# Performance work log

Hardware: AMD Instinct MI355X
Metric: run time of the kernel (lower is better)

The kernel has to match this reference:

```python
"""Hybrid autoregressive decoder trunk: DEPTH layers of parallel head groups
(differential attention | short gated convolution | RWKV-7 time mixing) sharing one
RMSNorm, one combined input projection and one output projection, followed by a
squared-ReLU MLP, then a final RMSNorm.

Inputs:  x (BATCH, SEQ, D_MODEL) float32, per-layer parameters stacked on a leading DEPTH axis.
Output:  (BATCH, SEQ, D_MODEL)
"""
import math
import jax, jax.numpy as jnp
from jax import lax
import numpy as np

D_MODEL = 1024
BATCH = 8
SEQ = 4096
DEPTH = 2

HEAD_DIM = 64
ATT_HEADS = 6
CONV_GROUPS = 4
RWKV_HEADS = 6
ATT_W = ATT_HEADS * HEAD_DIM
CONV_W = CONV_GROUPS * HEAD_DIM
RWKV_W = RWKV_HEADS * HEAD_DIM
D_MIX = ATT_W + CONV_W + RWKV_W
DIFF_HALF = HEAD_DIM // 2
CONV_K = 3
DECAY_LORA = 64
ICLR_LORA = 64
GATE_LORA = 128
RWKV_SPLITS = (RWKV_W, RWKV_W, RWKV_W, DECAY_LORA, ICLR_LORA, GATE_LORA)
RWKV_COLS = 3 * RWKV_W + DECAY_LORA + ICLR_LORA + GATE_LORA
N_IN = 3 * ATT_W + 3 * CONV_W + RWKV_COLS
D_FF = 4 * D_MODEL
Q_BLOCK = 128
NORM_EPS = 1e-6
GN_EPS = 64e-5


def _split_points(sizes):
    return [int(s) for s in np.cumsum(sizes)[:-1]]


def rms_norm(x, g):
    xf = x.astype(jnp.float32)
    y = xf * lax.rsqrt(jnp.mean(xf * xf, axis=-1, keepdims=True) + NORM_EPS)
    return (y * g.astype(jnp.float32)).astype(x.dtype)


def diff_attention(q, k, v, lam, subln_g, lambda_init):
    '''Causal NoPE differential attention. q,k,v: (B,S,ATT_W) -> (B,S,ATT_W).'''
    bsz, seq, _ = q.shape
    nb = seq // Q_BLOCK
    q = q.astype(jnp.float32).reshape(bsz, seq, ATT_HEADS, 2, DIFF_HALF).transpose(3, 0, 2, 1, 4)
    k = k.astype(jnp.float32).reshape(bsz, seq, ATT_HEADS, 2, DIFF_HALF).transpose(3, 0, 2, 1, 4)
    v = v.astype(jnp.float32).reshape(bsz, seq, ATT_HEADS, HEAD_DIM).transpose(0, 2, 1, 3)
    q_blocks = q.reshape(2, bsz, ATT_HEADS, nb, Q_BLOCK, DIFF_HALF).transpose(3, 0, 1, 2, 4, 5)
    key_pos = jnp.arange(seq)
    lam = lam.astype(jnp.float32)
    scale = DIFF_HALF ** -0.5

    def one_block(args):
        q_blk, blk = args
        q_pos = blk * Q_BLOCK + jnp.arange(Q_BLOCK)
        causal = key_pos[None, :] <= q_pos[:, None]
        s = jnp.einsum('nbhqd,nbhkd->nbhqk', q_blk, k) * scale
        p = jax.nn.softmax(jnp.where(causal, s, -jnp.inf), axis=-1)
        return jnp.einsum('bhqk,bhkd->bhqd', p[0] - lam * p[1], v)

    o = lax.map(one_block, (q_blocks, jnp.arange(nb)))
    o = o.transpose(1, 0, 3, 2, 4).reshape(bsz, seq, ATT_HEADS, HEAD_DIM)
    o = o * lax.rsqrt(jnp.mean(o * o, axis=-1, keepdims=True) + NORM_EPS)
    o = o * subln_g.astype(jnp.float32) * (1.0 - lambda_init)
    return o.reshape(bsz, seq, ATT_W)


def short_conv(b, c, u, conv_w):
    '''y = B * causal_depthwise_conv3(C * u); conv_w (CONV_K, CONV_W), taps oldest -> current.'''
    seq = u.shape[1]
    z = c * u
    zp = jnp.pad(z, ((0, 0), (CONV_K - 1, 0), (0, 0)))
    y = sum(conv_w[j] * zp[:, j:j + seq] for j in range(CONV_K))
    return b * y


def rwkv7_time_mix(p, shift_mu, w0, w_up, a0, a_up, g_up, k_k, k_a, r_k, lnx_g, lnx_b):
    '''RWKV-7 time mixing on projected columns p: (B,S,RWKV_COLS) -> (B,S,RWKV_W).'''
    f32 = jnp.float32
    bsz, seq, _ = p.shape
    p = p.astype(f32)
    p_prev = jnp.pad(p, ((0, 0), (1, 0), (0, 0)))[:, :seq]
    z = p + shift_mu.astype(f32) * (p_prev - p)
    r, k, v, w_dn, a_dn, g_dn = jnp.split(z, _split_points(RWKV_SPLITS), axis=-1)
    w = w0.astype(f32) + jnp.tanh(w_dn) @ w_up.astype(f32)
    decay = jnp.exp(-jnp.exp(-jax.nn.softplus(-w) - 0.5))
    a = jax.nn.sigmoid(a0.astype(f32) + a_dn @ a_up.astype(f32))
    g = jax.nn.sigmoid(g_dn) @ g_up.astype(f32)
    kk = k * k_k.astype(f32)
    k = k * (1.0 + (a - 1.0) * k_a.astype(f32))
    heads = lambda t: t.reshape(bsz, seq, RWKV_HEADS, HEAD_DIM)
    r, decay, k, v, kk, a = [heads(t) for t in (r, decay, k, v, kk, a)]
    kk = kk / jnp.maximum(jnp.sqrt(jnp.sum(kk * kk, axis=-1, keepdims=True)), 1e-12)

    def step(state, inp):
        r_t, w_t, k_t, v_t, kk_t, a_t = inp
        sa = jnp.einsum('bhvk,bhk->bhv', state, -kk_t)
        state = (state * w_t[:, :, None, :]
                 + sa[..., None] * (kk_t * a_t)[:, :, None, :]
                 + v_t[..., None] * k_t[:, :, None, :])
        y_t = jnp.einsum('bhvk,bhk->bhv', state, r_t)
        return state, y_t

    xs = tuple(t.transpose(1, 0, 2, 3) for t in (r, decay, k, v, kk, a))
    state0 = jnp.zeros((bsz, RWKV_HEADS, HEAD_DIM, HEAD_DIM), f32)
    _, y = lax.scan(step, state0, xs)
    y = y.transpose(1, 0, 2, 3)
    mu = jnp.mean(y, axis=-1, keepdims=True)
    var = jnp.mean(jnp.square(y - mu), axis=-1, keepdims=True)
    yn = (y - mu) * lax.rsqrt(var + GN_EPS)
    yn = yn * lnx_g.astype(f32).reshape(RWKV_HEADS, HEAD_DIM) + lnx_b.astype(f32).reshape(RWKV_HEADS, HEAD_DIM)
    bonus = jnp.sum(r * k * r_k.astype(f32), axis=-1, keepdims=True) * v
    return (yn + bonus).reshape(bsz, seq, RWKV_W) * g


def setup_inputs(seed: int = 0) -> dict:
    key = jax.random.key(seed)
    ks = iter(jax.random.split(key, 32))
    f32 = jnp.float32
    nrm = lambda shape, scale: jax.random.normal(next(ks), shape, f32) * scale
    uni = lambda shape: jax.random.uniform(next(ks), shape, f32)
    L = DEPTH
    return {
        'x': nrm((BATCH, SEQ, D_MODEL), 1.0),
        'norm_mix_g': 1.0 + nrm((L, D_MODEL), 0.02),
        'w_in': nrm((L, D_MODEL, N_IN), D_MODEL ** -0.5),
        'lam_q1': nrm((L, DIFF_HALF), 0.1),
        'lam_k1': nrm((L, DIFF_HALF), 0.1),
        'lam_q2': nrm((L, DIFF_HALF), 0.1),
        'lam_k2': nrm((L, DIFF_HALF), 0.1),
        'subln_g': 1.0 + nrm((L, HEAD_DIM), 0.02),
        'conv_w': nrm((L, CONV_K, CONV_W), CONV_K ** -0.5),
        'shift_mu': uni((L, RWKV_COLS)),
        'rwkv_w0': -6.0 + 5.0 * uni((L, RWKV_W)),
        'rwkv_w_up': nrm((L, DECAY_LORA, RWKV_W), 0.1 * DECAY_LORA ** -0.5),
        'rwkv_a0': nrm((L, RWKV_W), 0.1),
        'rwkv_a_up': nrm((L, ICLR_LORA, RWKV_W), 0.5 * ICLR_LORA ** -0.5),
        'rwkv_g_up': nrm((L, GATE_LORA, RWKV_W), GATE_LORA ** -0.5),
        'rwkv_k_k': 0.85 + nrm((L, RWKV_W), 0.02),
        'rwkv_k_a': 1.0 + nrm((L, RWKV_W), 0.02),
        'rwkv_r_k': nrm((L, RWKV_HEADS, HEAD_DIM), 0.1),
        'lnx_g': 1.0 + nrm((L, RWKV_W), 0.02),
        'lnx_b': nrm((L, RWKV_W), 0.02),
        'w_out': nrm((L, D_MIX, D_MODEL), D_MIX ** -0.5),
        'norm_mlp_g': 1.0 + nrm((L, D_MODEL), 0.02),
        'w_mlp_up': nrm((L, D_MODEL, D_FF), D_MODEL ** -0.5),
        'w_mlp_down': nrm((L, D_FF, D_MODEL), D_FF ** -0.5),
        'final_norm_g': 1.0 + nrm((D_MODEL,), 0.02),
    }


def reference(x, norm_mix_g, w_in, lam_q1, lam_k1, lam_q2, lam_k2, subln_g, conv_w,
              shift_mu, rwkv_w0, rwkv_w_up, rwkv_a0, rwkv_a_up, rwkv_g_up, rwkv_k_k,
              rwkv_k_a, rwkv_r_k, lnx_g, lnx_b, w_out, norm_mlp_g, w_mlp_up, w_mlp_down,
              final_norm_g):
    f32 = jnp.float32
    for l in range(DEPTH):
        h = rms_norm(x, norm_mix_g[l])
        proj = h @ w_in[l]
        p_att, p_conv, p_rwkv = jnp.split(proj, [3 * ATT_W, 3 * ATT_W + 3 * CONV_W], axis=-1)

        q, k, v = jnp.split(p_att, 3, axis=-1)
        lambda_init = 0.8 - 0.6 * math.exp(-0.3 * l)
        lam = (jnp.exp(jnp.sum(lam_q1[l].astype(f32) * lam_k1[l].astype(f32)))
               - jnp.exp(jnp.sum(lam_q2[l].astype(f32) * lam_k2[l].astype(f32)))
               + lambda_init)
        o_att = diff_attention(q, k, v, lam, subln_g[l], lambda_init)

        b_gate, c_gate, u = jnp.split(p_conv, 3, axis=-1)
        o_conv = short_conv(b_gate, c_gate, u, conv_w[l])

        o_rwkv = rwkv7_time_mix(p_rwkv, shift_mu[l], rwkv_w0[l], rwkv_w_up[l], rwkv_a0[l],
                                rwkv_a_up[l], rwkv_g_up[l], rwkv_k_k[l], rwkv_k_a[l],
                                rwkv_r_k[l], lnx_g[l], lnx_b[l])

        mixed = jnp.concatenate([o_att.astype(x.dtype), o_conv.astype(x.dtype),
                                 o_rwkv.astype(x.dtype)], axis=-1)
        x = x + mixed @ w_out[l]

        h = rms_norm(x, norm_mlp_g[l])
        x = x + jnp.square(jax.nn.relu(h @ w_mlp_up[l])) @ w_mlp_down[l]
    return rms_norm(x, final_norm_g)
```

## Files before the change

### kernel.hip

```cpp
#include <hip/hip_runtime.h>
#include <hip/hip_cooperative_groups.h>
#include <hip/hip_bf16.h>
#include <cstdio>
#include <cstdint>
#include <cmath>
namespace pg8 {
#define PG8_LAS __attribute__((address_space(3)))
typedef unsigned short bf16_t;
typedef short bf16x8 __attribute__((ext_vector_type(8)));
typedef float f32x4 __attribute__((ext_vector_type(4)));
typedef unsigned u32x4 __attribute__((ext_vector_type(4)));
constexpr int BM = 256, BK = 64, HALF = 128, HTB = HALF * BK * 2  , STAGE_BYTES = 8 * HTB, NXCD = 8, WGM = 8;

__host__ __device__ __forceinline__ int lds_byte(int r, int c) { const int st = (r >> 4) * 2 + (c >> 5), rr = r & 15, cc = c & 31, ob = rr * 64 + cc * 2; return st * 1024 + (ob ^ (((ob >> 9) & 1) << 5)); }
__host__ __device__ __forceinline__ void stage_rc(int b, int& R, int& C) { const int st = b / 1024, sb = b % 1024, swz = sb ^ (((sb >> 9) & 1) << 5); R = (st >> 1) * 16 + swz / 64; C = (st & 1) * 32 + (swz % 64) / 2; }
__host__ __device__ __forceinline__ int perm32(int rho) { const int n = rho >> 4, i = rho & 15; return 8 * (i >> 2) + 4 * n + (i & 3); }

struct Unit { int pm, pn; };
struct Gemm { const bf16_t* A; const bf16_t* Bt; int M, N, K; };

struct StaticOrder {
    int nM, nN, nwg, G, c;
    __host__ __device__ void init(int M, int N, int G_, int c_) { nM = M / BM; nN = N / BM; nwg = nM * nN; G = G_; c = c_; }
    __host__ __device__ bool next(int i, Unit& u) const {
// ... 416 lines not shown
constexpr int DMODEL = 1024, SEQ = 4096, M = 32768, NIN = 3328, FF = 4096;
constexpr int RW = 384, RCOLS = 1408, ROFF = 1920, COFF = 1152;
constexpr float NORM_EPS = 1e-6f, GN_EPS = 64e-5f;
constexpr size_t MiB = 1u << 20;
constexpr size_t WS_CTL = 0, CTL_ZERO_BYTES = 65536;
constexpr int CW_BAR = 4096;
constexpr size_t WS_WIN = 1 * MiB, WS_WOUT = 14 * MiB, WS_WUP = 18 * MiB, WS_WDN = 34 * MiB, WS_LORA = 50 * MiB;
constexpr size_t WS_XB = 51 * MiB, WS_PROJ = 115 * MiB, WS_MIX = 323 * MiB, WS_S = 387 * MiB, WS_END = 507 * MiB;
constexpr size_t WS_HID = 115 * MiB;
constexpr size_t SARR = (size_t)M * RW;
constexpr int LORA_L = 384 * 64 * 2 + 384 * 128;
constexpr int LDS_BYTES = 147456, MISC_OFF = 131072;
constexpr int SCAN_WGS = 96, ATT_ITEMS = 768;

#ifndef PROBE
#define PROBE 0
#endif
struct Args { const float* in[25]; float* out; unsigned char* ws; int i0, i1; };

DI float wave_sum(float v) {
#pragma unroll
    for (int o = 1; o < 64; o <<= 1) v += __shfl_xor(v, o);
    return v;
}
DI unsigned f2bf(float f) { unsigned u = __builtin_bit_cast(unsigned, f); return (u + 0x7fffu + ((u >> 16) & 1u)) >> 16; }
DI unsigned pk2(float lo, float hi) { return f2bf(lo) | (f2bf(hi) << 16); }
DI float bflo(unsigned w) { return __uint_as_float(w << 16); }
DI float bfhi(unsigned w) { return __uint_as_float(w & 0xffff0000u); }
DI float bf1(const bf16* p) { return __uint_as_float(((unsigned)*p) << 16); }
DI void unpack8(v4u w, float* f) { f[0] = bflo(w.x); f[1] = bfhi(w.x); f[2] = bflo(w.y); f[3] = bfhi(w.y); f[4] = bflo(w.z); f[5] = bfhi(w.z); f[6] = bflo(w.w); f[7] = bfhi(w.w); }
DI v4u pack8(const float* f) { v4u o; o.x = pk2(f[0], f[1]); o.y = pk2(f[2], f[3]); o.z = pk2(f[4], f[5]); o.w = pk2(f[6], f[7]); return o; }
DI float sigmoidf_(float x) { return 1.f / (1.f + __expf(-x)); }
DI float tanhf_(float x) { const float e = __expf(2.f * x); return 1.f - 2.f / (e + 1.f); }
template <int CTRL> DI float dpp_add(float x) { return x + __int_as_float(__builtin_amdgcn_update_dpp(0, __float_as_int(x), CTRL, 0xf, 0xf, true)); }
DI float red16(float x) { x = dpp_add<0xB1>(x); x = dpp_add<0x4E>(x); x = dpp_add<0x141>(x); x = dpp_add<0x140>(x); return x; }

#define XB_TMO      128
#define XB_XCNT(j)  (256  + 64 * (j))
#define XB_XSUB(j)  (1280 + 64 * (j))
#define XB_XGEN(j)  (2304 + 64 * (j))
#define XB_TOP      3328
#define XB_TOPGEN   3392
#define XCD_BAR_WORDS 3456
#define XB_SPIN_CAP (1u << 18)

__device__ __forceinline__ unsigned xb_ld(unsigned* p)              { return __hip_atomic_load(p, __ATOMIC_RELAXED, __HIP_MEMORY_SCOPE_AGENT); }
__device__ __forceinline__ unsigned xb_add(unsigned* p, unsigned v) { return __hip_atomic_fetch_add(p, v, __ATOMIC_RELAXED, __HIP_MEMORY_SCOPE_AGENT); }
__device__ __forceinline__ unsigned xb_xcc_id() { return (unsigned)__builtin_amdgcn_s_getreg((3 << 11) | 20) & 0xFu; }
#define XB_SPIN(cond, bar) do { unsigned _sp = 0; while (cond) { __builtin_amdgcn_s_sleep(1); \
    if ((++_sp & 255u) == 0u) { if (xb_ld(&(bar)[XB_TMO])) break; if (_sp > XB_SPIN_CAP) { atomicAdd(&(bar)[XB_TMO], 1u); break; } } } } while (0)

struct XcdBarrier {
    unsigned* bar; unsigned x;
    volatile LAS unsigned* st;
};

__device__ __forceinline__ XcdBarrier xcd_barrier_post(unsigned* bar, volatile LAS unsigned* st) {
    XcdBarrier b; b.bar = bar; b.x = xb_xcc_id(); b.st = st;
    if (threadIdx.x == 0) (void)xb_add(&bar[XB_XCNT(b.x)], 1u);
    return b;
}
__device__ __forceinline__ void xcd_barrier_complete(unsigned* bar, unsigned x, unsigned& nloc, unsigned& nx) {
    const unsigned G = gridDim.x * gridDim.y * gridDim.z;
    unsigned sum, cnt, mine, sp = 0u;
    for (;;) {
        sum = 0u; cnt = 0u; mine = 0u;
#pragma unroll
        for (unsigned j = 0; j < 16; ++j) { const unsigned c = xb_ld(&bar[XB_XCNT(j)]); sum += c; cnt += (c > 0u) ? 1u : 0u; mine = (j == x) ? c : mine; }
        if (sum == G) break;
        __builtin_amdgcn_s_sleep(1);
        if ((++sp & 255u) == 0u) { if (xb_ld(&bar[XB_TMO])) break; if (sp > XB_SPIN_CAP) { atomicAdd(&bar[XB_TMO], 1u); break; } }
    }
    nloc = mine > 0u ? mine : 1u; nx = cnt > 0u ? cnt : 1u;
}

__device__ __forceinline__ void xcd_barrier(const XcdBarrier& b) {
    asm volatile("s_waitcnt vmcnt(0)" ::: "memory");
    __syncthreads();
    if (threadIdx.x == 0) {
        unsigned* bar = b.bar;
        __builtin_amdgcn_s_waitcnt(0);
        unsigned nloc = b.st[0], nx = b.st[1];
        if (nloc == 0u) { xcd_barrier_complete(bar, b.x, nloc, nx); b.st[0] = nloc; b.st[1] = nx; }
        const unsigned old = xb_add(&bar[XB_XSUB(b.x)], 1u);
        const unsigned gen = old / nloc;
        if (old + 1u == (gen + 1u) * nloc) {
            __builtin_amdgcn_fence(__ATOMIC_RELEASE, "agent");
            asm volatile("s_waitcnt vmcnt(0)" ::: "memory");
            const unsigned og = xb_add(&bar[XB_TOP], 1u);
            const unsigned tg = og / nx;
            if (og + 1u == (tg + 1u) * nx) xb_add(&bar[XB_TOPGEN], 1u);
            else XB_SPIN(xb_ld(&bar[XB_TOPGEN]) == tg, bar);
            __builtin_amdgcn_fence(__ATOMIC_ACQUIRE, "agent");
            xb_add(&bar[XB_XGEN(b.x)], 1u);
            asm volatile("s_waitcnt vmcnt(0)" ::: "memory");
        } else {
            XB_SPIN(xb_ld(&bar[XB_XGEN(b.x)]) == gen, bar);
            __builtin_amdgcn_fence(__ATOMIC_ACQUIRE, "agent");
            asm volatile("s_waitcnt vmcnt(0)" ::: "memory");
        }
    }
    __syncthreads();
}


struct Frame {
    LAS unsigned char* lds;
    int tid, lane, wave, G, gw, NGW;
    const float* const* in;
    float* out; unsigned char* ws;
};
DI const float* INP(const Frame& F, int k) { asm volatile("" : "+s"(k)); return F.in[k]; }
#define F_WIN  ((bf16*)(F.ws + WS_WIN))
#define F_WOUT ((bf16*)(F.ws + WS_WOUT))
#define F_WUP  ((bf16*)(F.ws + WS_WUP))
#define F_WDN  ((bf16*)(F.ws + WS_WDN))
#define F_LORA ((bf16*)(F.ws + WS_LORA))
#define F_XB   ((bf16*)(F.ws + WS_XB))
#define F_PROJ ((bf16*)(F.ws + WS_PROJ))
#define F_MIX  ((bf16*)(F.ws + WS_MIX))
#define F_HID  ((bf16*)(F.ws + WS_HID))
#define F_S_r  ((bf16*)(F.ws + WS_XB))
#define F_S_ld ((bf16*)(F.ws + WS_XB) + SARR)
#define F_S_k  ((bf16*)(F.ws + WS_S))
#define F_S_v  ((bf16*)(F.ws + WS_S) + SARR)
#define F_S_n  ((bf16*)(F.ws + WS_S) + 2 * SARR)
#define F_S_b  ((bf16*)(F.ws + WS_S) + 3 * SARR)
#define F_S_g  ((bf16*)(F.ws + WS_S) + 4 * SARR)
#define F_ctl  ((unsigned*)(F.ws + WS_CTL))

DI void transpose_item(const float* W, int K, int N, bf16* WT, LAS float* scr, int item, int lane, const float* gk, float cs, int csn) {
    const int nblk = N / 32, kb = item / nblk, nb = item % nblk, k0 = 64 * kb, n0 = 32 * nb;
    const float colscale = (n0 + (lane & 31) < csn) ? cs : 1.f;
#pragma unroll 8
    for (int i = 0; i < 32; ++i) { const int kk = 2 * i + (lane >> 5); float v = W[(size_t)(k0 + kk) * N + n0 + (lane & 31)]; if (gk) v *= gk[k0 + kk]; scr[kk * 33 + (lane & 31)] = v * colscale; }
    asm volatile("s_waitcnt lgkmcnt(0)" ::: "memory");
    const int c = lane & 7;
#pragma unroll
    for (int j = 0; j < 4; ++j) { const int n = (lane >> 3) + 8 * j; const LAS float* s = scr + (8 * c) * 33 + n;
        v4u o; o.x = pk2(s[0 * 33], s[1 * 33]); o.y = pk2(s[2 * 33], s[3 * 33]); o.z = pk2(s[4 * 33], s[5 * 33]); o.w = pk2(s[6 * 33], s[7 * 33]);
        *(v4u*)(WT + (size_t)(n0 + n) * K + k0 + 8 * c) = o; }
    asm volatile("s_waitcnt lgkmcnt(0)" ::: "memory");
}
DI Frame refresh(const Frame& F0) { Frame F = F0; int t = threadIdx.x; asm volatile("" : "+v"(t)); int bxx = blockIdx.x; asm volatile("" : "+s"(bxx)); F.tid = t; F.lane = t & 63; F.wave = __builtin_amdgcn_readfirstlane(t >> 6); F.gw = bxx * NWAVES + F.wave; return F; }
DI void prologue(const Frame& F0) { Frame F = refresh(F0);
    LAS float* scr = (LAS float*)(F.lds + F.wave * 16384);
    constexpr int I_IN = 16 * 104, I_OUT = 16 * 32, I_UP = 16 * 128, I_DN = 64 * 32, I_LW = 12, I_LG = 24;
    constexpr int PER = I_IN + I_OUT + I_UP + I_DN + 2 * I_LW + I_LG;
    constexpr float C2 = 0.17677669529663687f * 1.4426950408889634f;
    for (int it = F.gw; it < 2 * PER; it += F.NGW) {
        const int l = it / PER; int r = it % PER;
        if (r < I_IN) { transpose_item(INP(F, 2) + (size_t)l * DMODEL * NIN, DMODEL, NIN, F_WIN + (size_t)l * NIN * DMODEL, scr, r, F.lane, INP(F, 1) + l * DMODEL, C2, 384); continue; } r -= I_IN;
        if (r < I_OUT) { transpose_item(INP(F, 20) + (size_t)l * DMODEL * DMODEL, DMODEL, DMODEL, F_WOUT + (size_t)l * DMODEL * DMODEL, scr, r, F.lane, nullptr, 1.f, 0); continue; } r -= I_OUT;
        if (r < I_UP) { transpose_item(INP(F, 22) + (size_t)l * DMODEL * FF, DMODEL, FF, F_WUP + (size_t)l * FF * DMODEL, scr, r, F.lane, INP(F, 21) + l * DMODEL, 1.f, 0); continue; } r -= I_UP;
        if (r < I_DN) { transpose_item(INP(F, 23) + (size_t)l * FF * DMODEL, FF, DMODEL, F_WDN + (size_t)l * DMODEL * FF, scr, r, F.lane, nullptr, 1.f, 0); continue; } r -= I_DN;
        bf16* L = F_LORA + (size_t)l * LORA_L;
        if (r < I_LW) { transpose_item(INP(F, 11) + (size_t)l * 64 * RW, 64, RW, L, scr, r, F.lane, nullptr, 1.f, 0); continue; } r -= I_LW;
        if (r < I_LW) { transpose_item(INP(F, 13) + (size_t)l * 64 * RW, 64, RW, L + RW * 64, scr, r, F.lane, nullptr, 1.f, 0); continue; } r -= I_LW;
        transpose_item(INP(F, 14) + (size_t)l * 128 * RW, 128, RW, L + 2 * RW * 64, scr, r, F.lane, nullptr, 1.f, 0);
    }
}
DI void rms_rows_bf16(const Frame& F0, const float* src, bf16* dst) { Frame F = refresh(F0);
    for (int m = F.gw; m < M; m += F.NGW) {
        const f32x4* xr = (const f32x4*)(src + (size_t)m * DMODEL) + F.lane;
        f32x4 v[4]; float s2 = 0.f;
#pragma unroll
        for (int j = 0; j < 4; ++j) { v[j] = xr[64 * j]; s2 += (v[j].x * v[j].x + v[j].y * v[j].y) + (v[j].z * v[j].z + v[j].w * v[j].w); }
        const float rstd = 1.f / sqrtf(wave_sum(s2) * (1.f / DMODEL) + NORM_EPS);
        v2u* o8 = (v2u*)(dst + (size_t)m * DMODEL) + F.lane;
#pragma unroll
        for (int j = 0; j < 4; ++j) { v2u w; w.x = pk2(v[j].x * rstd, v[j].y * rstd); w.y = pk2(v[j].z * rstd, v[j].w * rstd); o8[64 * j] = w; }
    }
}
DI void final_norm(const Frame& F0, float* x, const float* g) { Frame F = refresh(F0);
    for (int m = F.gw; m < M; m += F.NGW) {
        f32x4* xr = (f32x4*)(x + (size_t)m * DMODEL) + F.lane; const f32x4* gr = (const f32x4*)g + F.lane;
        f32x4 v[4]; float s2 = 0.f;
#pragma unroll
        for (int j = 0; j < 4; ++j) { v[j] = xr[64 * j]; s2 += (v[j].x * v[j].x + v[j].y * v[j].y) + (v[j].z * v[j].z + v[j].w * v[j].w); }
        const float rstd = 1.f / sqrtf(wave_sum(s2) * (1.f / DMODEL) + NORM_EPS);
#pragma unroll
        for (int j = 0; j < 4; ++j) xr[64 * j] = v[j] * rstd * gr[64 * j];
    }
}

DI void loadz8(const bf16* prow, bool first, const float* mu, int col, float* z) {
    const v4u p = *(const v4u*)(prow + col); v4u q = (v4u){0u, 0u, 0u, 0u}; if (!first) q = *(const v4u*)(prow - NIN + col);
    const f32x4 m0 = *(const f32x4*)(mu + col), m1 = *(const f32x4*)(mu + col + 4);
    float pf[8], qf[8]; unpack8(p, pf); unpack8(q, qf);
#pragma unroll
    for (int j = 0; j < 4; ++j) { z[j] = pf[j] + m0[j] * (qf[j] - pf[j]); z[4 + j] = pf[4 + j] + m1[j] * (qf[4 + j] - pf[4 + j]); }
}
DI float loadz1(const bf16* prow, bool first, float mu, int col) { const float p = bf1(prow + col); const float q = first ? 0.f : bf1(prow - NIN + col); return p + mu * (q - p); }

DI void prep_phase(const Frame& F0, int l) { Frame F = refresh(F0);
    const float* mu = INP(F, 9) + l * RCOLS;
    const float* w0 = INP(F, 10) + l * RW; const float* a0 = INP(F, 12) + l * RW; const float* kkw = INP(F, 15) + l * RW; const float* kaw = INP(F, 16) + l * RW;
    const bf16* WUT = F_LORA + (size_t)l * LORA_L; const bf16* AUT = WUT + RW * 64; const bf16* GUT = AUT + RW * 64;
    const int row = F.lane & 15, kq = F.lane >> 4;
    for (int tile = F.gw; tile < M / 16; tile += F.NGW) {
        const int t0 = tile * 16;
        bf16x8 Aw[2], Aa[2], Ag[4];
        { const int t = t0 + row; const bool first = (t % SEQ) == 0; const bf16* prow = F_PROJ + (size_t)t * NIN + ROFF; float z[8];
#pragma unroll
          for (int ks = 0; ks < 2; ++ks) { loadz8(prow, first, mu, 1152 + ks * 32 + kq * 8, z);
#pragma unroll
              for (int j = 0; j < 8; ++j) z[j] = tanhf_(z[j]);
              Aw[ks] = __builtin_bit_cast(bf16x8, pack8(z)); }
#pragma unroll
          for (int ks = 0; ks < 2; ++ks) { loadz8(prow, first, mu, 1216 + ks * 32 + kq * 8, z); Aa[ks] = __builtin_bit_cast(bf16x8, pack8(z)); }
#pragma unroll
          for (int ks = 0; ks < 4; ++ks) { loadz8(prow, first, mu, 1280 + ks * 32 + kq * 8, z);
#pragma unroll
              for (int j = 0; j < 8; ++j) z[j] = sigmoidf_(z[j]);
              Ag[ks] = __builtin_bit_cast(bf16x8, pack8(z)); } }
#pragma unroll 1
        for (int hd = 0; hd < 6; ++hd) {
            float kkv[4][4], av[4][4], ss[4] = {0.f, 0.f, 0.f, 0.f};
#pragma unroll
            for (int cgi = 0; cgi < 4; ++cgi) {
                const int ch = hd * 64 + cgi * 16 + row;
                f32x4 cw = (f32x4){0.f, 0.f, 0.f, 0.f}, ca = cw, cgt = cw;
#pragma unroll
                for (int ks = 0; ks < 2; ++ks) {
                    const bf16x8 bw = *(const bf16x8*)(WUT + (size_t)ch * 64 + ks * 32 + kq * 8); cw = __builtin_amdgcn_mfma_f32_16x16x32_bf16(Aw[ks], bw, cw, 0, 0, 0);
                    const bf16x8 ba = *(const bf16x8*)(AUT + (size_t)ch * 64 + ks * 32 + kq * 8); ca = __builtin_amdgcn_mfma_f32_16x16x32_bf16(Aa[ks], ba, ca, 0, 0, 0); }
#pragma unroll
                for (int ks = 0; ks < 4; ++ks) { const bf16x8 bg = *(const bf16x8*)(GUT + (size_t)ch * 128 + ks * 32 + kq * 8); cgt = __builtin_amdgcn_mfma_f32_16x16x32_bf16(Ag[ks], bg, cgt, 0, 0, 0); }
                const float w0c = w0[ch], a0c = a0[ch], kkc = kkw[ch], kac = kaw[ch], mur = mu[ch], muk = mu[RW + ch], muv = mu[2 * RW + ch];
#pragma unroll
                for (int j = 0; j < 4; ++j) {
                    const int tt = t0 + kq * 4 + j; const bool fj = (tt % SEQ) == 0; const bf16* pr = F_PROJ + (size_t)tt * NIN + ROFF;
                    const float zr = loadz1(pr, fj, mur, ch), zk = loadz1(pr, fj, muk, RW + ch), zv = loadz1(pr, fj, muv, 2 * RW + ch);
                    const float wl = w0c + cw[j];
                    const float xs = -wl; const float sp = fmaxf(xs, 0.f) + __logf(1.f + __expf(-fabsf(xs)));
                    const float ld = -__expf(-sp - 0.5f);
                    const float a = sigmoidf_(a0c + ca[j]);
                    const float kk = zk * kkc, kp = zk * (1.f + (a - 1.f) * kac);
                    kkv[cgi][j] = kk; av[cgi][j] = a; ss[j] += kk * kk;
                    const size_t idx = (size_t)tt * RW + ch;
                    F_S_r[idx] = (bf16)f2bf(zr); F_S_ld[idx] = (bf16)f2bf(ld); F_S_k[idx] = (bf16)f2bf(kp); F_S_v[idx] = (bf16)f2bf(zv); F_S_g[idx] = (bf16)f2bf(cgt[j]);
                }
            }
#pragma unroll
            for (int j = 0; j < 4; ++j) { float s = ss[j]; s += __shfl_xor(s, 1); s += __shfl_xor(s, 2); s += __shfl_xor(s, 4); s += __shfl_xor(s, 8); ss[j] = 1.f / fmaxf(sqrtf(s), 1e-12f); }
#pragma unroll
            for (int cgi = 0; cgi < 4; ++cgi)
#pragma unroll
                for (int j = 0; j < 4; ++j) { const int tt = t0 + kq * 4 + j; const size_t idx = (size_t)tt * RW + hd * 64 + cgi * 16 + row; const float kn = kkv[cgi][j] * ss[j];
                    F_S_n[idx] = (bf16)f2bf(-kn); F_S_b[idx] = (bf16)f2bf(kn * av[cgi][j]); }
        }
    }
    const float* cw_ = INP(F, 8) + l * 3 * 256;
    for (int it = F.gw; it < M / 2; it += F.NGW) {
        const int t = it * 2 + (F.lane >> 5), c8 = (F.lane & 31) * 8, pos = t % SEQ;
        const bf16* base = F_PROJ + (size_t)t * NIN + COFF + c8;
        float b8[8], g8[8], u8[8], acc[8], w8[8];
        unpack8(*(const v4u*)base, b8);
#pragma unroll
        for (int j = 0; j < 8; ++j) acc[j] = 0.f;
#pragma unroll
        for (int d = 0; d < 3; ++d) {
            const int back = 2 - d;
            if (pos >= back) {
                const bf16* pb = base - (size_t)back * NIN;
                unpack8(*(const v4u*)(pb + 256), g8); unpack8(*(const v4u*)(pb + 512), u8);
                const f32x4 wa = *(const f32x4*)(cw_ + d * 256 + c8), wb = *(const f32x4*)(cw_ + d * 256 + c8 + 4);
                w8[0] = wa.x; w8[1] = wa.y; w8[2] = wa.z; w8[3] = wa.w; w8[4] = wb.x; w8[5] = wb.y; w8[6] = wb.z; w8[7] = wb.w;
#pragma unroll
                for (int j = 0; j < 8; ++j) acc[j] += w8[j] * (g8[j] * u8[j]);
            }
        }
#pragma unroll
        for (int j = 0; j < 8; ++j) acc[j] *= b8[j];
        *(v4u*)(F_MIX + (size_t)t * DMODEL + 384 + c8) = pack8(acc);
    }
}

DI void post_phase(const Frame& F0, int l) { Frame F = refresh(F0);
    const float* rk = INP(F, 17) + l * RW; const float* lg = INP(F, 18) + l * RW; const float* lb = INP(F, 19) + l * RW;
    for (int it = F.gw; it < M * 6 / 8; it += F.NGW) {
        const int pair = it * 8 + (F.lane >> 3), t = pair / 6, hd = pair % 6, ch = hd * 64 + (F.lane & 7) * 8;
        bf16* yp = F_MIX + (size_t)t * DMODEL + 640 + ch; const size_t idx = (size_t)t * RW + ch;
        float y[8], r[8], k[8], v[8], g[8], o[8];
        unpack8(*(const v4u*)yp, y); unpack8(*(const v4u*)(F_S_r + idx), r); unpack8(*(const v4u*)(F_S_k + idx), k); unpack8(*(const v4u*)(F_S_v + idx), v); unpack8(*(const v4u*)(F_S_g + idx), g);
        float s = 0.f, dot = 0.f;
#pragma unroll
        for (int j = 0; j < 8; ++j) { s += y[j]; dot += r[j] * k[j] * rk[ch + j]; }
        s += __shfl_xor(s, 1); s += __shfl_xor(s, 2); s += __shfl_xor(s, 4);
        dot += __shfl_xor(dot, 1); dot += __shfl_xor(dot, 2); dot += __shfl_xor(dot, 4);
        const float mean = s * (1.f / 64.f); float q = 0.f;
#pragma unroll
        for (int j = 0; j < 8; ++j) { const float d = y[j] - mean; q += d * d; }
        q += __shfl_xor(q, 1); q += __shfl_xor(q, 2); q += __shfl_xor(q, 4);
        const float rstd = 1.f / sqrtf(q * (1.f / 64.f) + GN_EPS);
#pragma unroll
        for (int j = 0; j < 8; ++j) o[j] = ((y[j] - mean) * rstd * lg[ch + j] + lb[ch + j] + dot * v[j]) * g[j];
        *(v4u*)yp = pack8(o);
    }
}

DI void scan_wg(const Frame& F0, int sw) { Frame F = refresh(F0);
    const int bh = sw >> 1, half = sw & 1, b = bh / 6, hd = bh % 6;
    const int rloc = F.wave * 4 + (F.lane >> 4), kp = F.lane & 15;
    const size_t tb = (size_t)b * SEQ; const int cb = hd * 64;
    LAS unsigned char* const lds = F.lds;
    constexpr int BUFB = 6 * 8192, YOFF = 2 * BUFB;
    v4u st[3];
#define SCAN_LOAD(c) do { _Pragma("unroll") for (int i = 0; i < 3; ++i) { const int p = F.tid + 512 * i, a = p >> 8, tt = (p & 255) >> 3, c8 = (p & 7) * 8; \
        const bf16* src = (a == 0 ? F_S_r : a == 1 ? F_S_ld : a == 2 ? F_S_k : a == 3 ? F_S_v : a == 4 ? F_S_n : F_S_b); \
        st[i] = *(const v4u*)(src + (tb + (size_t)(c) * 32 + tt) * RW + cb + c8); } } while (0)
#define SCAN_STORE(bufsel) do { _Pragma("unroll") for (int i = 0; i < 3; ++i) { const int p = F.tid + 512 * i, a = p >> 8, tt = (p & 255) >> 3, c8 = (p & 7) * 8; \
        float f[8]; unpack8(st[i], f); if (a == 1) { _Pragma("unroll") for (int j = 0; j < 8; ++j) f[j] = __expf(f[j]); } \
        LAS f32x4* d = (LAS f32x4*)(lds + (bufsel) * BUFB + a * 8192 + tt * 256 + c8 * 4); d[0] = (f32x4){f[0], f[1], f[2], f[3]}; d[1] = (f32x4){f[4], f[5], f[6], f[7]}; } } while (0)
    SCAN_LOAD(0); SCAN_STORE(0);
    __syncthreads();
    f32x4 s = (f32x4){0.f, 0.f, 0.f, 0.f};
#pragma unroll 1
    for (int c = 0; c < SEQ / 32; ++c) {
        const int cur = c & 1;
        if (c + 1 < SEQ / 32) SCAN_LOAD(c + 1);
        const LAS unsigned char* bb = lds + cur * BUFB + kp * 16;
        const LAS unsigned char* vb = lds + cur * BUFB + 3 * 8192 + (half * 32 + rloc) * 4;
        LAS float* yb = (LAS float*)(lds + YOFF + cur * 4096) + rloc;
        typedef float f32x2v __attribute__((ext_vector_type(2)));
        f32x4 rv = *(const LAS f32x4*)(bb + 0 * 8192), wv = *(const LAS f32x4*)(bb + 1 * 8192), kv = *(const LAS f32x4*)(bb + 2 * 8192);
        f32x4 nv = *(const LAS f32x4*)(bb + 4 * 8192), bv = *(const LAS f32x4*)(bb + 5 * 8192);
        float vv = *(const LAS float*)(vb);
#pragma unroll 8
        for (int tt = 0; tt < 32; ++tt) {
            const int tn = (tt + 1) & 31;
            const f32x4 rv2 = *(const LAS f32x4*)(bb + 0 * 8192 + tn * 256), wv2 = *(const LAS f32x4*)(bb + 1 * 8192 + tn * 256), kv2 = *(const LAS f32x4*)(bb + 2 * 8192 + tn * 256);
            const f32x4 nv2 = *(const LAS f32x4*)(bb + 4 * 8192 + tn * 256), bv2 = *(const LAS f32x4*)(bb + 5 * 8192 + tn * 256);
            const float vv2 = *(const LAS float*)(vb + tn * 256);
            f32x2v d2 = (f32x2v){s.x, s.y} * (f32x2v){nv.x, nv.y}; d2 = (f32x2v){s.z, s.w} * (f32x2v){nv.z, nv.w} + d2;
            float sa = red16(d2.x + d2.y);
            const f32x4 q = s * wv + kv * vv;
            s = bv * sa + q;
            f32x2v y2 = (f32x2v){s.x, s.y} * (f32x2v){rv.x, rv.y}; y2 = (f32x2v){s.z, s.w} * (f32x2v){rv.z, rv.w} + y2;
            const float y = red16(y2.x + y2.y);
            yb[tt * 32] = y;
            rv = rv2; wv = wv2; kv = kv2; nv = nv2; bv = bv2; vv = vv2;
        }
        if (c + 1 < SEQ / 32) SCAN_STORE(cur ^ 1);
        __syncthreads();
        {
            const int tt = F.tid >> 4, r2 = (F.tid & 15) * 2;
            const LAS float* ys = (const LAS float*)(lds + YOFF + cur * 4096) + tt * 32 + r2;
            *(unsigned*)(F_MIX + (tb + (size_t)c * 32 + tt) * DMODEL + 640 + cb + half * 32 + r2) = pk2(ys[0], ys[1]);
        }
    }
#undef SCAN_LOAD
#undef SCAN_STORE
    __syncthreads();
}

DI void mix_phase(const Frame& F0, int l, char* ldsg) { Frame F = refresh(F0);
#ifndef SKIP_SCAN
    if ((int)blockIdx.x < SCAN_WGS) { scan_wg(F, (int)blockIdx.x); if (PROBE & 2) scan_wg(F, (int)blockIdx.x); }
#endif
    const float* lq1 = INP(F, 3) + l * 32; const float* lk1 = INP(F, 4) + l * 32; const float* lq2 = INP(F, 5) + l * 32; const float* lk2 = INP(F, 6) + l * 32;
    float d1 = 0.f, d2 = 0.f;
    for (int i = 0; i < 32; ++i) { d1 += lq1[i] * lk1[i]; d2 += lq2[i] * lk2[i]; }
    const float lambda_init = (l == 0) ? 0.2f : 0.35550906759f;
    const float lam = __expf(d1) - __expf(d2) + lambda_init;
    const float* sg = INP(F, 7) + l * 64;
    volatile LAS unsigned* qslot = (volatile LAS unsigned*)(F.lds + MISC_OFF + 64);
    for (int rep = 0; rep < ((PROBE & 4) ? 2 : 1); ++rep)
    for (;;) {
        if (F.tid == 0) *qslot = atomicAdd(F_ctl + 64 * (1 + l + 2 * rep), 1u);
        __syncthreads();
        const unsigned idx = (unsigned)__builtin_amdgcn_readfirstlane((int)*qslot);
        __syncthreads();
        if (idx >= (unsigned)ATT_ITEMS) break;
        const int qb = 15 - (int)(idx / 48u), bh = (int)(idx % 48u), b = bh / 6, h = bh % 6;
        const attn_body::bf16* P = (const attn_body::bf16*)F_PROJ;
#ifndef SKIP_ATT
#pragma unroll 1
        for (int ns = 0; ns < 2; ++ns)
            attn_body::attn_unit<8>(b, h, qb, ns, lam, sg, 1.f - lambda_init, P, P + 384, P + 768, (attn_body::bf16*)F_MIX, ldsg);
#endif
    }
}

__global__ void __launch_bounds__(NWAVES * 64, 2) mega_fwd(Args args) {
    extern __shared__ __attribute__((aligned(16))) unsigned char lds[];
    cg::grid_group grid = cg::this_grid();
    Frame F;
    F.lds = (LAS unsigned char*)lds;
    F.tid = threadIdx.x; F.lane = F.tid & 63; F.wave = __builtin_amdgcn_readfirstlane(F.tid >> 6);
    F.G = gridDim.x; F.gw = (int)blockIdx.x * NWAVES + F.wave; F.NGW = F.G * NWAVES;
    F.in = args.in; F.out = args.out; F.ws = args.ws;
    const int G = F.G;
    if (F.tid < 32) ((LAS unsigned*)(F.lds + MISC_OFF))[F.tid] = 0u;
    __syncthreads();
    XcdBarrier bar = xcd_barrier_post((unsigned*)(args.ws + WS_CTL) + CW_BAR, (volatile LAS unsigned*)(F.lds + MISC_OFF) + 8);

    prologue(F);
    rms_rows_bf16(F, INP(F, 0), F_XB);
    grid.sync();
#pragma unroll 1
    for (int l = 0; l < 2; ++l) {
        {
            pg8::Gemm g{F_XB, F_WIN + (size_t)l * NIN * DMODEL, M, NIN, DMODEL}; pg8::StaticOrder S; int bx = blockIdx.x; asm volatile("" : "+s"(bx)); S.init(M, NIN, G, bx);
            pg8::EpiBf16S<0> E{F_PROJ, NIN};
            GEMMCALL0 pg8::gemm_phase<pg8::EpiBf16S<0>, pg8::StaticOrder, true, true>(F.lds, g, S, E);
            if (PROBE & 1) { __syncthreads(); pg8::gemm_phase<pg8::EpiBf16S<0>, pg8::StaticOrder, true, true>(F.lds, g, S, E); }
        }
        xcd_barrier(bar);
#ifndef SKIP_PREP
        prep_phase(F, l);
        if (PROBE & 8) { __syncthreads(); prep_phase(F, l); }
#endif
        xcd_barrier(bar);
        mix_phase(F, l, (char*)lds);
        xcd_barrier(bar);
#ifndef SKIP_POST
        post_phase(F, l);
#endif
        xcd_barrier(bar);
        {
            pg8::Gemm g{F_MIX, F_WOUT + (size_t)l * DMODEL * DMODEL, M, DMODEL, DMODEL}; pg8::StaticOrder S; int bx = blockIdx.x; asm volatile("" : "+s"(bx)); S.init(M, DMODEL, G, bx);
            pg8::EpiResF32 E{l == 0 ? INP(F, 0) : (const float*)F.out, F.out, DMODEL};
            GEMMCALL1 pg8::gemm_phase<pg8::EpiResF32, pg8::StaticOrder, true, true>(F.lds, g, S, E);
        }
        xcd_barrier(bar);
        rms_rows_bf16(F, F.out, F_XB);
        if (PROBE & 16) { xcd_barrier(bar); rms_rows_bf16(F, F.out, F_XB); xcd_barrier(bar); rms_rows_bf16(F, F.out, F_XB); }
        if (PROBE & 32) { for (int q = 0; q < 10; ++q) xcd_barrier(bar); }
        xcd_barrier(bar);
        {
            pg8::Gemm g{F_XB, F_WUP + (size_t)l * FF * DMODEL, M, FF, DMODEL}; pg8::StaticOrder S; int bx = blockIdx.x; asm volatile("" : "+s"(bx)); S.init(M, FF, G, bx);
            pg8::EpiBf16S<2> E{F_HID, FF};
            GEMMCALL2 pg8::gemm_phase<pg8::EpiBf16S<2>, pg8::StaticOrder, true, true>(F.lds, g, S, E);
            if (PROBE & 1) { __syncthreads(); pg8::gemm_phase<pg8::EpiBf16S<2>, pg8::StaticOrder, true, true>(F.lds, g, S, E); }
        }
        xcd_barrier(bar);
        {
            pg8::Gemm g{F_HID, F_WDN + (size_t)l * DMODEL * FF, M, DMODEL, FF}; pg8::StaticOrder S; int bx = blockIdx.x; asm volatile("" : "+s"(bx)); S.init(M, DMODEL, G, bx);
            pg8::EpiResF32 E{(const float*)F.out, F.out, DMODEL};
            GEMMCALL3 pg8::gemm_phase<pg8::EpiResF32, pg8::StaticOrder, true, true>(F.lds, g, S, E);
        }
        xcd_barrier(bar);
        if (l == 0) { rms_rows_bf16(F, F.out, F_XB); xcd_barrier(bar); }
    }
    final_norm(F, F.out, INP(F, 24));
}

extern "C" void kernel_launch(void* const* d_in, const int* in_sizes, int n_in, void* d_out, int out_size, void* d_ws, size_t ws_size, hipStream_t stream) {
    static int grid = 0;
    if (grid == 0) {
        if (n_in != 25 || in_sizes[0] != M * DMODEL || out_size != M * DMODEL || ws_size < WS_END) {
            fprintf(stderr, "kernel_launch: unexpected problem geometry (n_in %d, in0 %d, out %d, ws %zu)\n", n_in, n_in > 0 ? in_sizes[0] : -1, out_size, ws_size); grid = -1; return; }
        int dev = 0, cus = 0, per_cu = 0;
        if (hipGetDevice(&dev) != hipSuccess || hipDeviceGetAttribute(&cus, hipDeviceAttributeMultiprocessorCount, dev) != hipSuccess) { grid = -1; return; }
        if (hipFuncSetAttribute((const void*)mega_fwd, hipFuncAttributeMaxDynamicSharedMemorySize, LDS_BYTES) != hipSuccess) { fprintf(stderr, "kernel_launch: hipFuncSetAttribute failed\n"); grid = -1; return; }
        if (hipOccupancyMaxActiveBlocksPerMultiprocessor(&per_cu, (const void*)mega_fwd, NWAVES * 64, LDS_BYTES) != hipSuccess || per_cu < 1) { fprintf(stderr, "kernel_launch: occupancy query gave %d\n", per_cu); (void)hipGetLastError(); per_cu = 1; }
        grid = cus * per_cu;
    }
    if (grid < 0) return;
    (void)hipMemsetAsync((char*)d_ws + WS_CTL, 0, CTL_ZERO_BYTES, stream);
    Args a{};
    for (int i = 0; i < 25; ++i) a.in[i] = (const float*)d_in[i];
    a.out = (float*)d_out; a.ws = (unsigned char*)d_ws; a.i0 = 0; a.i1 = 0;
    void* kargs[] = {&a};
    const hipError_t e = hipLaunchCooperativeKernel((const void*)mega_fwd, dim3(grid), dim3(NWAVES * 64), kargs, LDS_BYTES, stream);
    if (e != hipSuccess) fprintf(stderr, "kernel_launch: cooperative launch failed: %s (grid %d)\n", hipGetErrorString(e), grid);
}
```

Before: 4.056 ms.

## Warp-specialize RWKV scan into loader and compute waves, two state rows per lane

The RWKV-7 scan workgroup is split in two. Waves 4-7 become loaders that stage the next 32-token chunk into LDS and write the previous chunk's outputs to global memory. Waves 0-3 run the recurrence, each lane now carrying two state rows, so half the waves cover all 32 rows. This takes global loads, exp conversion and output stores off the serial critical path, and the shuffle reductions for the two rows can overlap. The cost is half as many waves doing the latency-bound recurrence and higher register pressure per compute lane.

```diff
diff --git a/kernel.hip b/kernel.hip
--- a/kernel.hip
+++ b/kernel.hip
@@ -742,56 +742,59 @@
 
 DI void scan_wg(const Frame& F0, int sw) { Frame F = refresh(F0);
     const int bh = sw >> 1, half = sw & 1, b = bh / 6, hd = bh % 6;
-    const int rloc = F.wave * 4 + (F.lane >> 4), kp = F.lane & 15;
     const size_t tb = (size_t)b * SEQ; const int cb = hd * 64;
     LAS unsigned char* const lds = F.lds;
     constexpr int BUFB = 6 * 8192, YOFF = 2 * BUFB;
-    v4u st[3];
-#define SCAN_LOAD(c) do { _Pragma("unroll") for (int i = 0; i < 3; ++i) { const int p = F.tid + 512 * i, a = p >> 8, tt = (p & 255) >> 3, c8 = (p & 7) * 8; \
+    const bool loader = F.wave >= 4; const int ltid = F.tid - 256;
+#define SCAN_STAGE(c, bufsel, P0, NP, STRIDE) do { _Pragma("unroll") for (int i = 0; i < (NP); ++i) { const int p = (P0) + (STRIDE) * i, a = p >> 8, tt = (p & 255) >> 3, c8 = (p & 7) * 8; \
         const bf16* src = (a == 0 ? F_S_r : a == 1 ? F_S_ld : a == 2 ? F_S_k : a == 3 ? F_S_v : a == 4 ? F_S_n : F_S_b); \
-        st[i] = *(const v4u*)(src + (tb + (size_t)(c) * 32 + tt) * RW + cb + c8); } } while (0)
-#define SCAN_STORE(bufsel) do { _Pragma("unroll") for (int i = 0; i < 3; ++i) { const int p = F.tid + 512 * i, a = p >> 8, tt = (p & 255) >> 3, c8 = (p & 7) * 8; \
-        float f[8]; unpack8(st[i], f); if (a == 1) { _Pragma("unroll") for (int j = 0; j < 8; ++j) f[j] = __expf(f[j]); } \
+        const v4u raw = *(const v4u*)(src + (tb + (size_t)(c) * 32 + tt) * RW + cb + c8); \
+        float f[8]; unpack8(raw, f); if (a == 1) { _Pragma("unroll") for (int j = 0; j < 8; ++j) f[j] = __expf(f[j]); } \
         LAS f32x4* d = (LAS f32x4*)(lds + (bufsel) * BUFB + a * 8192 + tt * 256 + c8 * 4); d[0] = (f32x4){f[0], f[1], f[2], f[3]}; d[1] = (f32x4){f[4], f[5], f[6], f[7]}; } } while (0)
-    SCAN_LOAD(0); SCAN_STORE(0);
+#define SCAN_YOUT(c, bufsel) do { _Pragma("unroll") for (int i = 0; i < 2; ++i) { const int e = ltid + 256 * i, tt = e >> 4, r2 = (e & 15) * 2; \
+        const LAS float* ys = (const LAS float*)(lds + YOFF + (bufsel) * 4096) + tt * 32 + r2; \
+        *(unsigned*)(F_MIX + (tb + (size_t)(c) * 32 + tt) * DMODEL + 640 + cb + half * 32 + r2) = pk2(ys[0], ys[1]); } } while (0)
+    SCAN_STAGE(0, 0, F.tid, 3, 512);
     __syncthreads();
-    f32x4 s = (f32x4){0.f, 0.f, 0.f, 0.f};
+    typedef float f32x2v __attribute__((ext_vector_type(2)));
+    const int rp = F.wave * 8 + (F.lane >> 4) * 2, kp = F.lane & 15;
+    f32x4 s0 = (f32x4){0.f, 0.f, 0.f, 0.f}, s1 = s0;
 #pragma unroll 1
     for (int c = 0; c < SEQ / 32; ++c) {
         const int cur = c & 1;
-        if (c + 1 < SEQ / 32) SCAN_LOAD(c + 1);
-        const LAS unsigned char* bb = lds + cur * BUFB + kp * 16;
-        const LAS unsigned char* vb = lds + cur * BUFB + 3 * 8192 + (half * 32 + rloc) * 4;
-        LAS float* yb = (LAS float*)(lds + YOFF + cur * 4096) + rloc;
-        typedef float f32x2v __attribute__((ext_vector_type(2)));
-        f32x4 rv = *(const LAS f32x4*)(bb + 0 * 8192), wv = *(const LAS f32x4*)(bb + 1 * 8192), kv = *(const LAS f32x4*)(bb + 2 * 8192);
-        f32x4 nv = *(const LAS f32x4*)(bb + 4 * 8192), bv = *(const LAS f32x4*)(bb + 5 * 8192);
-        float vv = *(const LAS float*)(vb);
+        if (loader) {
+            if (c + 1 < SEQ / 32) SCAN_STAGE(c + 1, cur ^ 1, ltid, 6, 256);
+            if (c > 0) SCAN_YOUT(c - 1, cur ^ 1);
+        } else {
+            const LAS unsigned char* bb = lds + cur * BUFB + kp * 16;
+            const LAS unsigned char* vb = lds + cur * BUFB + 3 * 8192 + (half * 32 + rp) * 4;
+            LAS f32x2v* yb = (LAS f32x2v*)(lds + YOFF + cur * 4096 + rp * 4);
+            f32x4 rv = *(const LAS f32x4*)(bb + 0 * 8192), wv = *(const LAS f32x4*)(bb + 1 * 8192), kv = *(const LAS f32x4*)(bb + 2 * 8192);
+            f32x4 nv = *(const LAS f32x4*)(bb + 4 * 8192), bv = *(const LAS f32x4*)(bb + 5 * 8192);
+            f32x2v vv = *(const LAS f32x2v*)(vb);
 #pragma unroll 8
-        for (int tt = 0; tt < 32; ++tt) {
-            const int tn = (tt + 1) & 31;
-            const f32x4 rv2 = *(const LAS f32x4*)(bb + 0 * 8192 + tn * 256), wv2 = *(const LAS f32x4*)(bb + 1 * 8192 + tn * 256), kv2 = *(const LAS f32x4*)(bb + 2 * 8192 + tn * 256);
-            const f32x4 nv2 = *(const LAS f32x4*)(bb + 4 * 8192 + tn * 256), bv2 = *(const LAS f32x4*)(bb + 5 * 8192 + tn * 256);
-            const float vv2 = *(const LAS float*)(vb + tn * 256);
-            f32x2v d2 = (f32x2v){s.x, s.y} * (f32x2v){nv.x, nv.y}; d2 = (f32x2v){s.z, s.w} * (f32x2v){nv.z, nv.w} + d2;
-            float sa = red16(d2.x + d2.y);
-            const f32x4 q = s * wv + kv * vv;
-            s = bv * sa + q;
-            f32x2v y2 = (f32x2v){s.x, s.y} * (f32x2v){rv.x, rv.y}; y2 = (f32x2v){s.z, s.w} * (f32x2v){rv.z, rv.w} + y2;
-            const float y = red16(y2.x + y2.y);
-            yb[tt * 32] = y;
-            rv = rv2; wv = wv2; kv = kv2; nv = nv2; bv = bv2; vv = vv2;
+            for (int tt = 0; tt < 32; ++tt) {
+                const int tn = (tt + 1) & 31;
+                const f32x4 rv2 = *(const LAS f32x4*)(bb + 0 * 8192 + tn * 256), wv2 = *(const LAS f32x4*)(bb + 1 * 8192 + tn * 256), kv2 = *(const LAS f32x4*)(bb + 2 * 8192 + tn * 256);
+                const f32x4 nv2 = *(const LAS f32x4*)(bb + 4 * 8192 + tn * 256), bv2 = *(const LAS f32x4*)(bb + 5 * 8192 + tn * 256);
+                const f32x2v vv2 = *(const LAS f32x2v*)(vb + tn * 256);
+                f32x2v d0 = (f32x2v){s0.x, s0.y} * (f32x2v){nv.x, nv.y}; d0 = (f32x2v){s0.z, s0.w} * (f32x2v){nv.z, nv.w} + d0;
+                f32x2v d1 = (f32x2v){s1.x, s1.y} * (f32x2v){nv.x, nv.y}; d1 = (f32x2v){s1.z, s1.w} * (f32x2v){nv.z, nv.w} + d1;
+                const float sa0 = red16(d0.x + d0.y), sa1 = red16(d1.x + d1.y);
+                const f32x4 q0 = s0 * wv + kv * vv.x, q1 = s1 * wv + kv * vv.y;
+                s0 = bv * sa0 + q0; s1 = bv * sa1 + q1;
+                f32x2v y0 = (f32x2v){s0.x, s0.y} * (f32x2v){rv.x, rv.y}; y0 = (f32x2v){s0.z, s0.w} * (f32x2v){rv.z, rv.w} + y0;
+                f32x2v y1 = (f32x2v){s1.x, s1.y} * (f32x2v){rv.x, rv.y}; y1 = (f32x2v){s1.z, s1.w} * (f32x2v){rv.z, rv.w} + y1;
+                const float ya = red16(y0.x + y0.y), yc = red16(y1.x + y1.y);
+                yb[tt * 16] = (f32x2v){ya, yc};
+                rv = rv2; wv = wv2; kv = kv2; nv = nv2; bv = bv2; vv = vv2;
+            }
         }
-        if (c + 1 < SEQ / 32) SCAN_STORE(cur ^ 1);
         __syncthreads();
-        {
-            const int tt = F.tid >> 4, r2 = (F.tid & 15) * 2;
-            const LAS float* ys = (const LAS float*)(lds + YOFF + cur * 4096) + tt * 32 + r2;
-            *(unsigned*)(F_MIX + (tb + (size_t)c * 32 + tt) * DMODEL + 640 + cb + half * 32 + r2) = pk2(ys[0], ys[1]);
-        }
-    }
-#undef SCAN_LOAD
-#undef SCAN_STORE
+    }
+    if (loader) SCAN_YOUT(SEQ / 32 - 1, (SEQ / 32 - 1) & 1);
+#undef SCAN_STAGE
+#undef SCAN_YOUT
     __syncthreads();
 }
 
```

New measurement: 3.862 ms. 4.8% less time.
